# Optimization experiments

Hardware: AMD Instinct MI355X
Metric: run time of the kernel (lower is better)

## Reference

```python
import math
import jax
import jax.numpy as jnp
from jax import lax

D_MODEL = 1024
BATCH = 32
SEQ = 2048
DEPTH = 2
DEC_BATCH = 16
DEC_SEQ = 64
PAST_LEN = 1024

CHUNK = 64
N_MIXERS = 2
N_ATTN_LAYERS = (DEPTH + 1) // 2
N_SSM_LAYERS = DEPTH // 2
N_HEADS = 16
N_KV_HEADS = 4
HEAD_DIM = D_MODEL // N_HEADS
Q_PER_KV = N_HEADS // N_KV_HEADS
QKV_DIM = (N_HEADS + 2 * N_KV_HEADS) * HEAD_DIM
ROT_DIM = HEAD_DIM // 4
ROPE_THETA = 500000.0
WINDOW = 128
BAND_CHUNKS = WINDOW // CHUNK
GROUP_SIZE = 16
N_GROUPS = D_MODEL // GROUP_SIZE
STATE_DIM = 64
D_FF = 2816
CONV_WIDTH = 3
NORM_EPS = 1e-6
NEG_INF = -1e30


def rms_norm(x, g):
    x32 = x.astype(jnp.float32)
    y = x32 * lax.rsqrt(jnp.mean(x32 * x32, axis=-1, keepdims=True) + NORM_EPS) * g.astype(jnp.float32)
    return y.astype(x.dtype)


def partial_rope(x, pos):
    half = ROT_DIM // 2
    inv_freq = jnp.power(jnp.float32(ROPE_THETA), -jnp.arange(half, dtype=jnp.float32) * (2.0 / ROT_DIM))
    ang = pos.astype(jnp.float32)[:, None] * inv_freq[None, :]
    cos = jnp.cos(ang)[None, :, None, :]
    sin = jnp.sin(ang)[None, :, None, :]
    xf = x.astype(jnp.float32)
    x1 = xf[..., :half]
    x2 = xf[..., half:ROT_DIM]
    out = jnp.concatenate([x1 * cos - x2 * sin, x2 * cos + x1 * sin, xf[..., ROT_DIM:]], axis=-1)
    return out.astype(x.dtype)


def qkv_project(h, w_qkv, b_qkv, pos):
    b, t, _ = h.shape
    qkv = h @ w_qkv + b_qkv
    nq = N_HEADS * HEAD_DIM
    nk = N_KV_HEADS * HEAD_DIM
    q = qkv[..., :nq].reshape(b, t, N_HEADS, HEAD_DIM)
    k = qkv[..., nq:nq + nk].reshape(b, t, N_KV_HEADS, HEAD_DIM)
    v = qkv[..., nq + nk:].reshape(b, t, N_KV_HEADS, HEAD_DIM)
    return partial_rope(q, pos), partial_rope(k, pos), v


def sink_softmax(s, sink, mask=None):
    if mask is not None:
        s = jnp.where(mask, s, NEG_INF)
    m = jnp.maximum(jnp.max(s, axis=-1, keepdims=True), sink)
    p = jnp.exp(s - m)
    return p / (jnp.sum(p, axis=-1, keepdims=True) + jnp.exp(sink - m))


def attn_prompt(h, w_qkv, b_qkv, sinks, w_o, b_o):
    b, s_len, _ = h.shape
    n_c = s_len // CHUNK
    q, k, v = qkv_project(h, w_qkv, b_qkv, jnp.arange(s_len))
    qb = q.reshape(b, n_c, CHUNK, N_KV_HEADS, Q_PER_KV, HEAD_DIM)
    pad = ((0, 0), (BAND_CHUNKS * CHUNK, 0), (0, 0), (0, 0))
    kp = jnp.pad(k, pad).reshape(b, n_c + BAND_CHUNKS, CHUNK, N_KV_HEADS, HEAD_DIM)
    vp = jnp.pad(v, pad).reshape(b, n_c + BAND_CHUNKS, CHUNK, N_KV_HEADS, HEAD_DIM)
    kb = jnp.concatenate([kp[:, j:j + n_c] for j in range(BAND_CHUNKS + 1)], axis=2)
    vb = jnp.concatenate([vp[:, j:j + n_c] for j in range(BAND_CHUNKS + 1)], axis=2)
    sc = jnp.einsum('bnqhgd,bnkhd->bnhgqk', qb, kb).astype(jnp.float32) * (HEAD_DIM ** -0.5)
    key_pos = (jnp.arange(n_c)[:, None] - BAND_CHUNKS) * CHUNK + jnp.arange((BAND_CHUNKS + 1) * CHUNK)[None, :]
    mask = (key_pos >= 0)[None, :, None, None, None, :]
    sink = sinks.astype(jnp.float32).reshape(N_KV_HEADS, Q_PER_KV)[None, None, :, :, None, None]
    p = sink_softmax(sc, sink, mask)
    o = jnp.einsum('bnhgqk,bnkhd->bnqhgd', p.astype(vb.dtype), vb).reshape(b, s_len, D_MODEL)
    return o @ w_o + b_o, k[:, -WINDOW:], v[:, -WINDOW:]


def attn_sample(h, ck, cv, w_qkv, b_qkv, sinks, w_o, b_o):
    b, t, _ = h.shape
    q, k, v = qkv_project(h, w_qkv, b_qkv, PAST_LEN + jnp.arange(t))
    kk = jnp.concatenate([ck.astype(k.dtype), k], axis=1)
    vv = jnp.concatenate([cv.astype(v.dtype), v], axis=1)
    qg = q.reshape(b, t, N_KV_HEADS, Q_PER_KV, HEAD_DIM)
    sc = jnp.einsum('bqhgd,bkhd->bhgqk', qg, kk).astype(jnp.float32) * (HEAD_DIM ** -0.5)
    sink = sinks.astype(jnp.float32).reshape(N_KV_HEADS, Q_PER_KV)[None, :, :, None, None]
    p = sink_softmax(sc, sink)
    o = jnp.einsum('bhgqk,bkhd->bqhgd', p.astype(vv.dtype), vv).reshape(b, t, D_MODEL)
    w_rows = ck.shape[1]
    return o @ w_o + b_o, kk[:, -w_rows:], vv[:, -w_rows:]


def _affine_combine(e1, e2):
    ar1, ai1, br1, bi1 = e1
    ar2, ai2, br2, bi2 = e2
    return (ar2 * ar1 - ai2 * ai1,
            ar2 * ai1 + ai2 * ar1,
            ar2 * br1 - ai2 * bi1 + br2,
            ar2 * bi1 + ai2 * br1 + bi2)


def s5_discretize(lam_re, lam_im, log_dt, b_re, b_im):
    lr = lam_re.astype(jnp.float32)
    li = lam_im.astype(jnp.float32)
    dt = jnp.exp(log_dt.astype(jnp.float32))[:, None]
    mag = jnp.exp(lr * dt)
    lbar_re = mag * jnp.cos(li * dt)
    lbar_im = mag * jnp.sin(li * dt)
    nr = lbar_re - 1.0
    ni = lbar_im
    den = lr * lr + li * li
    cr = (nr * lr + ni * li) / den
    ci = (ni * lr - nr * li) / den
    br = b_re.astype(jnp.float32)
    bi = b_im.astype(jnp.float32)
    bbar_re = cr[..., None] * br - ci[..., None] * bi
    bbar_im = cr[..., None] * bi + ci[..., None] * br
    return lbar_re, lbar_im, bbar_re, bbar_im


def s5_mixer(h, h0_re, h0_im, lam_re, lam_im, log_dt, b_re, b_im, c_re, c_im, d_skip, w_glu, b_glu):
    b, t, _ = h.shape
    blk = min(t, CHUNK)
    n_blk = t // blk
    u = h.astype(jnp.float32).reshape(b, n_blk, blk, N_GROUPS, GROUP_SIZE).transpose(1, 0, 2, 3, 4)
    lr, li, bbr, bbi = s5_discretize(lam_re, lam_im, log_dt, b_re, b_im)
    cr = c_re.astype(jnp.float32)
    ci = c_im.astype(jnp.float32)

    def block(carry, u_blk):
        hr, hi = carry
        xr = jnp.einsum('blgi,gpi->blgp', u_blk, bbr)
        xi = jnp.einsum('blgi,gpi->blgp', u_blk, bbi)
        xr = xr.at[:, 0].add(lr * hr - li * hi)
        xi = xi.at[:, 0].add(lr * hi + li * hr)
        ar = jnp.broadcast_to(lr, xr.shape)
        ai = jnp.broadcast_to(li, xi.shape)
        _, _, sr, si = lax.associative_scan(_affine_combine, (ar, ai, xr, xi), axis=1)
        y = jnp.einsum('blgp,gip->blgi', sr, cr) - jnp.einsum('blgp,gip->blgi', si, ci)
        return (sr[:, -1], si[:, -1]), y

    (hr, hi), ys = lax.scan(block, (h0_re.astype(jnp.float32), h0_im.astype(jnp.float32)), u)
    y = ys.transpose(1, 0, 2, 3, 4).reshape(b, t, D_MODEL) + d_skip.astype(jnp.float32) * h.astype(jnp.float32)
    z = jax.nn.gelu(y).astype(h.dtype)
    ag = z @ w_glu + b_glu
    out = ag[..., :D_MODEL] * jax.nn.sigmoid(ag[..., D_MODEL:])
    return out, hr, hi


def conv_ffn(h, prev, w_up, conv_w, conv_b, w_down):
    t = h.shape[1]
    up = h @ w_up
    full = jnp.concatenate([prev.astype(up.dtype), up], axis=1)
    c = conv_b
    for j in range(CONV_WIDTH):
        c = c + conv_w[j] * full[:, j:j + t]
    y = (jax.nn.gelu(c[..., :D_FF]) * c[..., D_FF:]) @ w_down
    return y, full[:, -(CONV_WIDTH - 1):]


def setup_inputs(seed: int = 0) -> dict:
    key = jax.random.key(seed)
    ks = iter(jax.random.split(key, 40))
    f32 = jnp.float32

    def nrm(shape, scale=1.0):
        return jax.random.normal(next(ks), shape, f32) * scale

    na, ns = N_ATTN_LAYERS, N_SSM_LAYERS
    win_rows = min(WINDOW, PAST_LEN)
    lam_im = jnp.pi * jnp.arange(STATE_DIM, dtype=f32)[None, None, :] + nrm((ns, N_GROUPS, STATE_DIM), 0.01)
    return {
        'x_prompt': nrm((BATCH, SEQ, D_MODEL)),
        'x_sample': nrm((DEC_BATCH, DEC_SEQ, D_MODEL)),
        'cache_k': nrm((na, DEC_BATCH, win_rows, N_KV_HEADS, HEAD_DIM)),
        'cache_v': nrm((na, DEC_BATCH, win_rows, N_KV_HEADS, HEAD_DIM)),
        'state_ssm_re': nrm((ns, DEC_BATCH, N_GROUPS, STATE_DIM), 0.5),
        'state_ssm_im': nrm((ns, DEC_BATCH, N_GROUPS, STATE_DIM), 0.5),
        'cache_conv': nrm((DEPTH, DEC_BATCH, CONV_WIDTH - 1, 2 * D_FF)),
        'g_pre_mix': 1.0 + nrm((DEPTH, D_MODEL), 0.05),
        'g_post_mix': 1.0 + nrm((DEPTH, D_MODEL), 0.05),
        'g_pre_ffn': 1.0 + nrm((DEPTH, D_MODEL), 0.05),
        'g_post_ffn': 1.0 + nrm((DEPTH, D_MODEL), 0.05),
        'w_qkv': nrm((na, D_MODEL, QKV_DIM), D_MODEL ** -0.5),
        'b_qkv': nrm((na, QKV_DIM), 0.02),
        'attn_sinks': nrm((na, N_HEADS), 0.5),
        'w_o': nrm((na, D_MODEL, D_MODEL), D_MODEL ** -0.5),
        'b_o': nrm((na, D_MODEL), 0.02),
        'ssm_lam_re': -0.5 + nrm((ns, N_GROUPS, STATE_DIM), 0.01),
        'ssm_lam_im': lam_im,
        'ssm_log_dt': jax.random.uniform(next(ks), (ns, N_GROUPS), f32, math.log(1e-3), math.log(1e-1)),
        'ssm_b_re': nrm((ns, N_GROUPS, STATE_DIM, GROUP_SIZE), (2 * GROUP_SIZE) ** -0.5),
        'ssm_b_im': nrm((ns, N_GROUPS, STATE_DIM, GROUP_SIZE), (2 * GROUP_SIZE) ** -0.5),
        'ssm_c_re': nrm((ns, N_GROUPS, GROUP_SIZE, STATE_DIM), (2 * STATE_DIM) ** -0.5),
        'ssm_c_im': nrm((ns, N_GROUPS, GROUP_SIZE, STATE_DIM), (2 * STATE_DIM) ** -0.5),
        'ssm_d': nrm((ns, D_MODEL)),
        'w_glu': nrm((ns, D_MODEL, 2 * D_MODEL), D_MODEL ** -0.5),
        'b_glu': nrm((ns, 2 * D_MODEL), 0.02),
        'w_up': nrm((DEPTH, D_MODEL, 2 * D_FF), D_MODEL ** -0.5),
        'conv_w': nrm((DEPTH, CONV_WIDTH, 2 * D_FF), CONV_WIDTH ** -0.5),
        'conv_b': nrm((DEPTH, 2 * D_FF), 0.02),
        'w_down': nrm((DEPTH, D_FF, D_MODEL), D_FF ** -0.5),
    }


def reference(x_prompt, x_sample, cache_k, cache_v, state_ssm_re, state_ssm_im, cache_conv,
              g_pre_mix, g_post_mix, g_pre_ffn, g_post_ffn,
              w_qkv, b_qkv, attn_sinks, w_o, b_o,
              ssm_lam_re, ssm_lam_im, ssm_log_dt, ssm_b_re, ssm_b_im, ssm_c_re, ssm_c_im, ssm_d, w_glu, b_glu,
              w_up, conv_w, conv_b, w_down):
    xp, xs = x_prompt, x_sample
    bp = xp.shape[0]
    k_p, v_p, k_s, v_s = [], [], [], []
    re_p, im_p, re_s, im_s = [], [], [], []
    conv_p, conv_s = [], []
    for i in range(DEPTH):
        j = i // N_MIXERS
        hp = rms_norm(xp, g_pre_mix[i])
        hs = rms_norm(xs, g_pre_mix[i])
        if i % N_MIXERS == 0:
            mp, kpi, vpi = attn_prompt(hp, w_qkv[j], b_qkv[j], attn_sinks[j], w_o[j], b_o[j])
            ms, ksi, vsi = attn_sample(hs, cache_k[j], cache_v[j], w_qkv[j], b_qkv[j], attn_sinks[j], w_o[j], b_o[j])
            k_p.append(kpi)
            v_p.append(vpi)
            k_s.append(ksi)
            v_s.append(vsi)
        else:
            ssm_params = (ssm_lam_re[j], ssm_lam_im[j], ssm_log_dt[j], ssm_b_re[j], ssm_b_im[j],
                          ssm_c_re[j], ssm_c_im[j], ssm_d[j], w_glu[j], b_glu[j])
            h0 = jnp.zeros((bp, N_GROUPS, STATE_DIM), jnp.float32)
            mp, hrp, hip = s5_mixer(hp, h0, h0, *ssm_params)
            ms, hrs, his = s5_mixer(hs, state_ssm_re[j], state_ssm_im[j], *ssm_params)
            re_p.append(hrp)
            im_p.append(hip)
            re_s.append(hrs)
# ... rest of the reference not shown
```

## Files before the change

### kernel.hip

```cpp
#include <hip/hip_runtime.h>
#include <hip/hip_cooperative_groups.h>
#include <cstdio>
#include <cstdint>
namespace cg = cooperative_groups;

#define LAS __attribute__((address_space(3)))
typedef unsigned short bf16_t;
typedef short bf16x8 __attribute__((ext_vector_type(8)));
typedef short s16x4 __attribute__((ext_vector_type(4)));
typedef float f32x4 __attribute__((ext_vector_type(4)));
typedef float f32x16 __attribute__((ext_vector_type(16)));
typedef unsigned u32x4 __attribute__((ext_vector_type(4)));
typedef unsigned u32x2 __attribute__((ext_vector_type(2)));

constexpr int DM = 1024, NB = 32, SEQ = 2048, MP = NB * SEQ, DB = 16, DS = 64, MS = DB * DS, MT = MP + MS;
constexpr int QKVD = 1536, FF = 2816, FF2 = 5632, NSEG = MT / 64;
constexpr int KVROWS = MP + DB * 192;
constexpr float EPS = 1e-6f, LOG2E = 1.4426950408889634f, QSCALE = 0.125f * 1.4426950408889634f;
constexpr size_t O_Y = 0, O_KP = (size_t)MT * DM, O_VP = O_KP + (size_t)NB * 128 * 256, O_KS = O_VP + (size_t)NB * 128 * 256, O_VS = O_KS + (size_t)DB * 128 * 256,
                 O_REP = O_VS + (size_t)DB * 128 * 256, O_IMP = O_REP + NB * 4096, O_RES = O_IMP + NB * 4096, O_IMS = O_RES + DB * 4096,
                 O_CP = O_IMS + DB * 4096, O_CS = O_CP + (size_t)2 * NB * 2 * FF2, O_END = O_CS + (size_t)2 * DB * 2 * FF2;
constexpr size_t MiB = 1u << 20;
constexpr size_t WS_WQKV = 1 * MiB, WS_WO = 4 * MiB, WS_WGLU = 6 * MiB, WS_WUP = 10 * MiB, WS_WDN = 32 * MiB, WS_ROPE = 43 * MiB, WS_SS = 44 * MiB,
                 WS_A = 54 * MiB, WS_MB = 185 * MiB, WS_E = 316 * MiB, WS_G = 406 * MiB, WS_Q = WS_G, WS_K = WS_G + 132 * MiB, WS_V = WS_K + 34 * MiB, WS_END = WS_G + 358 * MiB;
static_assert(WS_WUP + (size_t)2 * FF2 * DM * 2 <= WS_WDN && WS_WDN + (size_t)2 * DM * FF * 2 <= WS_ROPE && WS_SS + (size_t)MT * 32 * 4 <= WS_A, "ws map 1");
static_assert(WS_A + (size_t)MT * DM * 2 <= WS_MB && WS_MB + (size_t)MT * DM * 2 <= WS_E && WS_E + (size_t)NSEG * 4 * FF2 * 4 <= WS_G, "ws map 2");
static_assert(WS_Q + (size_t)MT * DM * 2 <= WS_K && WS_K + (size_t)KVROWS * 256 * 2 <= WS_V && WS_V + (size_t)KVROWS * 256 * 2 <= WS_END && WS_G + (size_t)MT * FF * 2 <= WS_END, "ws map 3");

__device__ __forceinline__ unsigned cvt_pk_bf16(float lo, float hi) { unsigned r; asm volatile("v_cvt_pk_bf16_f32 %0, %1, %2" : "=v"(r) : "v"(lo), "v"(hi)); return r; }
__device__ __forceinline__ float bf2f(unsigned short b) { return __uint_as_float((unsigned)b << 16); }
__device__ __forceinline__ float gelu_tanh(float x) {
    const float x2 = x * x, u = x * (0.7978845608f + 0.0356774081f * x2);
    const float e = __builtin_amdgcn_exp2f(-2.885390082f * u);
    return x * __builtin_amdgcn_rcpf(1.0f + e);
}
__device__ __forceinline__ float sigmoid_f(float v) { return __builtin_amdgcn_rcpf(1.0f + __builtin_amdgcn_exp2f(-LOG2E * v)); }
__device__ __forceinline__ float wave_sum(float v) {
#pragma unroll
    for (int o = 1; o < 64; o <<= 1) v += __shfl_xor(v, o);
    return v;
}
// ... 305 lines not shown
__device__ __forceinline__ void transpose_item(const float* W, int K, int N, bf16_t* WT, int pair_half, LAS float* scr, int item, int lane) {
    const int nblk = N / 32, kb = item / nblk, nb = item % nblk, k0 = 64 * kb, n0 = 32 * nb;
#pragma unroll 8
    for (int i = 0; i < 32; ++i) { const int kk = 2 * i + (lane >> 5); scr[kk * 33 + (lane & 31)] = W[(size_t)(k0 + kk) * N + n0 + (lane & 31)]; }
    asm volatile("s_waitcnt lgkmcnt(0)" ::: "memory");
    int r0 = n0;
    if (pair_half > 0) { const int half = n0 / pair_half, c = n0 % pair_half; r0 = 256 * (c / 128) + 128 * half + (c % 128); }
    const int c = lane & 7;
#pragma unroll
    for (int j = 0; j < 4; ++j) { const int n = (lane >> 3) + 8 * j; const LAS float* s = scr + (8 * c) * 33 + n;
        u32x4 o; o.x = pk2(s[0 * 33], s[1 * 33]); o.y = pk2(s[2 * 33], s[3 * 33]); o.z = pk2(s[4 * 33], s[5 * 33]); o.w = pk2(s[6 * 33], s[7 * 33]);
        *(u32x4*)(WT + (size_t)(r0 + n) * K + k0 + 8 * c) = o; }
    asm volatile("s_waitcnt lgkmcnt(0)" ::: "memory");
}

template <bool HAS_M, bool HAS_NEXT>
__device__ __forceinline__ void row_pass(const float* xin, float* xout, const bf16_t* mrow, const float* ssrow, int nslots, const float* gpost, const float* gnext, bf16_t* arow, int lane) {
    f32x4 v[4];
#pragma unroll
    for (int j = 0; j < 4; ++j) v[j] = *((const f32x4*)xin + lane + 64 * j);
    if constexpr (HAS_M) {
        float s = (lane < nslots) ? ssrow[lane] : 0.f; s = wave_sum(s);
        const float rstd = 1.0f / sqrtf(s * (1.0f / DM) + EPS);
#pragma unroll
        for (int j = 0; j < 4; ++j) {
            const u32x2 mw = *((const u32x2*)mrow + lane + 64 * j); const f32x4 gp = *((const f32x4*)gpost + lane + 64 * j);
            v[j][0] += __uint_as_float(mw.x << 16) * rstd * gp[0]; v[j][1] += __uint_as_float(mw.x & 0xffff0000u) * rstd * gp[1];
            v[j][2] += __uint_as_float(mw.y << 16) * rstd * gp[2]; v[j][3] += __uint_as_float(mw.y & 0xffff0000u) * rstd * gp[3];
            *((f32x4*)xout + lane + 64 * j) = v[j];
        }
    }
    if constexpr (HAS_NEXT) {
        float s2 = 0.f;
#pragma unroll
        for (int j = 0; j < 4; ++j) s2 += (v[j][0] * v[j][0] + v[j][1] * v[j][1]) + (v[j][2] * v[j][2] + v[j][3] * v[j][3]);
        s2 = wave_sum(s2);
        const float rstd2 = 1.0f / sqrtf(s2 * (1.0f / DM) + EPS);
#pragma unroll
        for (int j = 0; j < 4; ++j) { const f32x4 gn = *((const f32x4*)gnext + lane + 64 * j);
            u32x2 w; w.x = cvt_pk_bf16(v[j][0] * rstd2 * gn[0], v[j][1] * rstd2 * gn[1]); w.y = cvt_pk_bf16(v[j][2] * rstd2 * gn[2], v[j][3] * rstd2 * gn[3]);
            *((u32x2*)arow + lane + 64 * j) = w; }
    }
}

__device__ __forceinline__ s16x4 vtr(LAS const unsigned char* p) { return __builtin_bit_cast(s16x4, __builtin_amdgcn_ds_read_tr16_b64_v4i16((LAS s16x4*)p)); }
__device__ __forceinline__ void attn_phase(LAS unsigned char* lds, const bf16_t* Qb, const bf16_t* Kb, const bf16_t* Vb, bf16_t* Ob, const float* sinks, int G, int blk) {
    const int tid = threadIdx.x, lane = tid & 63, w = __builtin_amdgcn_readfirstlane(tid >> 6), r32 = lane & 31, hi = lane >> 5;
    constexpr int KST = 144, VST = 192, KOFF = 0, VOFF = 192 * KST;
    constexpr int NUNITS = NB * 32 * 4 + DB * 4;
    for (int u = blk; u < NUNITS; u += G) {
        int qrow0, krow0, kb0, kvh;
        if (u < NB * 128) { const int b = u >> 7, rem = u & 127, c = rem >> 2; kvh = rem & 3; qrow0 = b * SEQ + c * 64; krow0 = qrow0 - 128; kb0 = c >= 2 ? 0 : 2 * (2 - c); }
        else { const int u2 = u - NB * 128, b = u2 >> 2; kvh = u2 & 3; qrow0 = MP + b * 64; krow0 = MP + b * 192; kb0 = 0; }
        __syncthreads();
#pragma unroll
        for (int i = 0; i < 3; ++i) { const int p = tid + 512 * i, row = p >> 3, ch = p & 7;
            if (row >= kb0 * 32) {
                const size_t go = (size_t)(krow0 + row) * 256 + kvh * 64 + ch * 8;
                const u32x4 kv = *(const u32x4*)(Kb + go), vv = *(const u32x4*)(Vb + go);
                *(LAS u32x4*)(lds + KOFF + row * KST + ch * 16) = kv; *(LAS u32x4*)(lds + VOFF + row * VST + ch * 16) = vv; } }
        const int hq = kvh * 4 + (w >> 1); const size_t qrow = (size_t)qrow0 + (w & 1) * 32 + r32;
        bf16x8 qf[4];
#pragma unroll
        for (int dk = 0; dk < 4; ++dk) qf[dk] = *(const bf16x8*)(Qb + qrow * DM + hq * 64 + dk * 16 + hi * 8);
        __syncthreads();
        f32x16 sc[6];
        float mx = -3.0e38f;
#pragma unroll
        for (int kb = 0; kb < 6; ++kb) {
            if (kb >= kb0) {
                f32x16 a = {};
#pragma unroll
                for (int dk = 0; dk < 4; ++dk) { const bf16x8 kf = *(const LAS bf16x8*)(lds + KOFF + (32 * kb + r32) * KST + (dk * 16 + hi * 8) * 2); a = __builtin_amdgcn_mfma_f32_32x32x16_bf16(kf, qf[dk], a, 0, 0, 0); }
#pragma unroll
                for (int r = 0; r < 16; ++r) mx = fmaxf(mx, a[r]);
                sc[kb] = a;
            }
        }
        mx = fmaxf(mx, __shfl_xor(mx, 32));
        const float sinkl = sinks[hq] * LOG2E; mx = fmaxf(mx, sinkl);
// ... 19 lines not shown
#pragma unroll
                    for (int db = 0; db < 2; ++db) {
                        LAS const unsigned char* vp = lds + vlane + (32 * kb + 16 * s) * VST + db * 64;
                        const s16x4 lo = vtr(vp), h4 = vtr(vp + 8 * VST);
                        const bf16x8 vf = (bf16x8){lo[0], lo[1], lo[2], lo[3], h4[0], h4[1], h4[2], h4[3]};
                        o[db] = __builtin_amdgcn_mfma_f32_32x32x16_bf16(vf, pf, o[db], 0, 0, 0);
                    }
                }
            }
        }
#pragma unroll
        for (int db = 0; db < 2; ++db)
#pragma unroll
            for (int rq = 0; rq < 4; ++rq) {
                u32x2 wv; wv.x = cvt_pk_bf16(o[db][4 * rq] * inv, o[db][4 * rq + 1] * inv); wv.y = cvt_pk_bf16(o[db][4 * rq + 2] * inv, o[db][4 * rq + 3] * inv);
                *(u32x2*)(Ob + qrow * DM + hq * 64 + 32 * db + 8 * rq + 4 * hi) = wv;
            }
    }
}

struct SsmP { const float *lam_re, *lam_im, *log_dt, *b_re, *b_im, *c_re, *c_im, *dsk, *st_re, *st_im; float *o_rep, *o_imp, *o_res, *o_ims; };
__device__ __forceinline__ void ssm_phase(LAS unsigned char* lds, const bf16_t* A3, bf16_t* Z, const SsmP P, int G, int blk) {
    const int tid = threadIdx.x, lane = tid & 63, w = __builtin_amdgcn_readfirstlane(tid >> 6), p = lane & 31, hi = lane >> 5;
    constexpr int IST = 72;
    LAS unsigned char* img = lds + w * (128 * IST);
    const bool samp = (w >= 4);
    const int nunits = samp ? (DB / 2) * 64 : (NB / 2) * 64, T = samp ? DS : SEQ;
    for (int uu = blk * 4 + (w & 3); uu < nunits; uu += G * 4) {
        const int bp = uu >> 6, g = uu & 63;
        const int rowbase0 = samp ? MP + (2 * bp) * DS : (2 * bp) * SEQ, bstride = T;
        const float dt = expf(P.log_dt[g]);
        float lbr[2], lbi[2], zr[2], zi[2], hr[2], hm[2];
#pragma unroll
// ... 18 lines not shown
        }
        const int ci = lane & 15, kg = lane >> 4;
        bf16x8 cfrag[4];
#pragma unroll
        for (int kb = 0; kb < 4; ++kb) {
            const float* cp = ((kb < 2) ? P.c_re : P.c_im) + ((size_t)(g * 16 + ci)) * 64 + 32 * (kb & 1) + 8 * kg; const float sg = (kb < 2) ? 1.f : -1.f;
            const f32x4 c0 = *(const f32x4*)cp, c1 = *(const f32x4*)(cp + 4);
            u32x4 wc_; wc_.x = cvt_pk_bf16(sg * c0[0], sg * c0[1]); wc_.y = cvt_pk_bf16(sg * c0[2], sg * c0[3]); wc_.z = cvt_pk_bf16(sg * c1[0], sg * c1[1]); wc_.w = cvt_pk_bf16(sg * c1[2], sg * c1[3]);
            cfrag[kb] = __builtin_bit_cast(bf16x8, wc_);
        }
        const f32x4 dsk4 = *(const f32x4*)(P.dsk + g * 16 + 4 * kg);
        const int hip = (p >> 2) & 1, jp = (p & 3) + 4 * (p >> 3);
        const bf16_t* uptr = A3 + ((size_t)(rowbase0 + hip * bstride + jp)) * DM + g * 16 + 8 * hi;
        const size_t yoff = ((size_t)(rowbase0 + ci)) * DM + g * 16 + 4 * kg; const size_t boff = (size_t)bstride * DM;
        const int nblk = T / 16;
        bf16x8 uf = *(const bf16x8*)uptr;
        u32x2 un0 = *(const u32x2*)(A3 + yoff), un1 = *(const u32x2*)(A3 + yoff + boff);
        for (int tb = 0; tb < nblk; ++tb) {
            const bf16x8 ucur = uf; const u32x2 uc0 = un0, uc1 = un1;
            if (tb + 1 < nblk) { uf = *(const bf16x8*)(uptr + (size_t)(tb + 1) * 16 * DM); un0 = *(const u32x2*)(A3 + yoff + (size_t)(tb + 1) * 16 * DM); un1 = *(const u32x2*)(A3 + yoff + boff + (size_t)(tb + 1) * 16 * DM); }
            f32x16 X[4];
#pragma unroll
            for (int cb = 0; cb < 4; ++cb) { f32x16 z = {}; X[cb] = __builtin_amdgcn_mfma_f32_32x32x16_bf16(ucur, bfrag[cb], z, 0, 0, 0); }
#pragma unroll
            for (int r = 0; r < 16; ++r) {
#pragma unroll
                for (int pp = 0; pp < 2; ++pp) {
                    const float nr = lbr[pp] * hr[pp] - lbi[pp] * hm[pp] + X[pp][r];
                    const float ni = lbr[pp] * hm[pp] + lbi[pp] * hr[pp] + X[2 + pp][r];
                    hr[pp] = nr; hm[pp] = ni; X[pp][r] = nr; X[2 + pp][r] = ni;
                }
            }
#pragma unroll
            for (int cb = 0; cb < 4; ++cb)
#pragma unroll
// ... 104 lines not shown
        if (r < I_GLU) { transpose_item(args.in[24], DM, 2 * DM, Wglu, DM, scr, r, lane); continue; } r -= I_GLU;
        if (r < 2 * I_UP) { const int l = r / I_UP; transpose_item(args.in[26] + (size_t)l * DM * FF2, DM, FF2, Wup + (size_t)l * FF2 * DM, FF, scr, r % I_UP, lane); continue; } r -= 2 * I_UP;
        { const int l = r / I_DN; transpose_item(args.in[29] + (size_t)l * FF * DM, FF, DM, Wdn + (size_t)l * DM * FF, 0, scr, r % I_DN, lane); }
    }
    for (int i = blk * 512 + tid; i < SEQ * 8; i += G * 512) { const int pos = i >> 3, f = i & 7; const float inv_freq = powf(500000.0f, -(float)f * 0.125f); const float ang = (float)pos * inv_freq;
        rope[pos * 16 + f] = cosf(ang); rope[pos * 16 + 8 + f] = sinf(ang); }
    for (int i = blk * 512 + tid; i < DB * 128 * 64; i += G * 512) {
        const int b = i / (128 * 64), rem = i % (128 * 64), row = rem >> 6, c4 = (rem & 63) * 4;
        const f32x4 kv = *(const f32x4*)(args.in[2] + ((size_t)(b * 128 + row)) * 256 + c4), vv = *(const f32x4*)(args.in[3] + ((size_t)(b * 128 + row)) * 256 + c4);
        u32x2 kw, vw; kw.x = cvt_pk_bf16(kv[0], kv[1]); kw.y = cvt_pk_bf16(kv[2], kv[3]); vw.x = cvt_pk_bf16(vv[0], vv[1]); vw.y = cvt_pk_bf16(vv[2], vv[3]);
        const size_t krow = (size_t)MP + b * 192 + row;
        *(u32x2*)(Kbuf + krow * 256 + c4) = kw; *(u32x2*)(Vbuf + krow * 256 + c4) = vw;
        if (row >= 64) { *(f32x4*)(out + O_KS + ((size_t)(b * 128 + row - 64)) * 256 + c4) = kv; *(f32x4*)(out + O_VS + ((size_t)(b * 128 + row - 64)) * 256 + c4) = vv; }
    }
    for (int m = gw; m < MT; m += NGW) { const float* xr = (m < MP) ? args.in[0] + (size_t)m * DM : args.in[1] + (size_t)(m - MP) * DM;
        row_pass<false, true>(xr, nullptr, nullptr, nullptr, 0, nullptr, args.in[7], Abuf + (size_t)m * DM, lane); }
}
template <bool HAS_NEXT>
__device__ __forceinline__ void phase_rows(const float* x_prompt, const float* x_sample, bool from_input, float* out, const bf16_t* Mbuf, const float* ss, int nslots, const float* gpost, const float* gnext, bf16_t* Abuf, int gw, int NGW, int lane) {
    for (int m = gw; m < MT; m += NGW) {
        const float* xr = from_input ? ((m < MP) ? x_prompt + (size_t)m * DM : x_sample + (size_t)(m - MP) * DM) : out + (size_t)m * DM;
        row_pass<true, HAS_NEXT>(xr, out + (size_t)m * DM, Mbuf + (size_t)m * DM, ss + (size_t)m * 32, nslots, gpost, gnext, HAS_NEXT ? Abuf + (size_t)m * DM : nullptr, lane);
    }
}
__device__ __forceinline__ void phase_up(LAS unsigned char* lds, const bf16_t* Abuf, const bf16_t* Wup_l, bf16_t* Gbuf, float* Ebuf, const float* cw, const float* cb, int G, int blk) {
    pg8::Gemm g{Abuf, Wup_l, MT, FF2, DM}; pg8::StaticOrder S; S.init(MT, FF2, G, blk);
    pg8::EpiUp E{Gbuf, Ebuf, cw, cb};
    pg8::gemm_phase<pg8::EpiUp, true, true>(lds, g, S, E);
}
__device__ __forceinline__ void phase_down(LAS unsigned char* lds, const bf16_t* Gbuf, const bf16_t* Wdn_l, bf16_t* Mbuf, float* ss, int G, int blk) {
    pg8::Gemm g{Gbuf, Wdn_l, MT, DM, FF}; pg8::StaticOrder S; S.init(MT, DM, G, blk);
    pg8::EpiPlainSS E{Mbuf, nullptr, ss};
    pg8::gemm_phase<pg8::EpiPlainSS, true, true>(lds, g, S, E);
}
__device__ __forceinline__ void phase_fix(const float* Ebuf, bf16_t* Gbuf, const float* cw, const float* cb, const float* cc, float* out, int l, int G, int blk, int tid) {
    for (int i = blk * 512 + tid; i < NSEG * 2 * (FF / 4); i += G * 512) {
        const int ri = i / (FF / 4), c4 = (i % (FF / 4)) * 4, seg = ri >> 1, j = ri & 1;
// ... 22 lines not shown
        *(f32x4*)o = v;
    }
}

__global__ void __launch_bounds__(512, 2) fwd_kernel(Args args) {
    extern __shared__ __attribute__((aligned(16))) unsigned char lds_raw[];
    LAS unsigned char* lds = (LAS unsigned char*)lds_raw;
    const int tid = threadIdx.x, lane = tid & 63, wave = __builtin_amdgcn_readfirstlane(tid >> 6);
    const int G = gridDim.x, blk = blockIdx.x;
    const int gw = blk * 8 + wave, NGW = G * 8;
    unsigned char* ws = args.ws; float* out = args.out;
    const float* x_prompt = args.in[0]; const float* x_sample = args.in[1];
    bf16_t* Wqkv = (bf16_t*)(ws + WS_WQKV); bf16_t* Wo = (bf16_t*)(ws + WS_WO); bf16_t* Wglu = (bf16_t*)(ws + WS_WGLU); bf16_t* Wup = (bf16_t*)(ws + WS_WUP); bf16_t* Wdn = (bf16_t*)(ws + WS_WDN);
    float* rope = (float*)(ws + WS_ROPE); float* ss = (float*)(ws + WS_SS);
    bf16_t* Abuf = (bf16_t*)(ws + WS_A); bf16_t* Mbuf = (bf16_t*)(ws + WS_MB); float* Ebuf = (float*)(ws + WS_E); bf16_t* Gbuf = (bf16_t*)(ws + WS_G);
    bf16_t* Qbuf = (bf16_t*)(ws + WS_Q); bf16_t* Kbuf = (bf16_t*)(ws + WS_K); bf16_t* Vbuf = (bf16_t*)(ws + WS_V);


    const int lo = args.ph_lo, hi_ = args.ph_hi;
    volatile LAS unsigned* misc = (volatile LAS unsigned*)(lds + 131072 + 1024);
    if (tid < 2) misc[tid] = 0u;
    __syncthreads();
    XcdBarrier xbar; xbar.bar = (unsigned*)ws; xbar.x = 0; xbar.st = nullptr;
    if (args.coop) xbar = xcd_barrier_post((unsigned*)ws, misc);
    if (args.coop == 2) cg::this_grid().sync();
#define IN(k) (lo <= (k) && (k) < hi_)
#define SEAM(k) do { if (args.coop && (k) + 1 < hi_) xcd_barrier(xbar); } while (0)
#define REP(k) _Pragma("unroll") for (int rep_ = 0; rep_ <= ((PROBE_REPMASK >> (k)) & 1); ++rep_)
    if (IN(0)) { REP(0) { phase_prologue(lds, args, ws, out, G, blk, wave, lane, tid); } SEAM(0); }
    if (IN(1)) { REP(1) {
        pg8::Gemm g{Abuf, Wqkv, MT, QKVD, DM}; pg8::StaticOrder S; S.init(MT, QKVD, G, blk);
        pg8::EpiQKV E{Qbuf, Kbuf, Vbuf, args.in[12], rope, out + O_KP, out + O_VP, out + O_KS, out + O_VS};
        pg8::gemm_phase<pg8::EpiQKV, true, true>(lds, g, S, E); } SEAM(1); }
    if (IN(2)) { REP(2) { attn_phase(lds, Qbuf, Kbuf, Vbuf, Qbuf, args.in[13], G, blk); } SEAM(2); }
    if (IN(3)) { REP(3) {
        pg8::Gemm g{Qbuf, Wo, MT, DM, DM}; pg8::StaticOrder S; S.init(MT, DM, G, blk);
        pg8::EpiPlainSS E{Mbuf, args.in[15], ss};
        pg8::gemm_phase<pg8::EpiPlainSS, true, true>(lds, g, S, E); } SEAM(3); }
    if (IN(4)) { REP(4) { phase_rows<true>(x_prompt, x_sample, true, out, Mbuf, ss, 16, args.in[8], args.in[9], Abuf, gw, NGW, lane); } SEAM(4); }
    if (IN(5)) { REP(5) { phase_up(lds, Abuf, Wup, Gbuf, Ebuf, args.in[27], args.in[28], G, blk); } SEAM(5); }
    if (IN(6)) { REP(6) { phase_fix(Ebuf, Gbuf, args.in[27], args.in[28], args.in[6], out, 0, G, blk, tid); } SEAM(6); }
    if (IN(7)) { REP(7) { phase_down(lds, Gbuf, Wdn, Mbuf, ss, G, blk); } SEAM(7); }
    if (IN(8)) { REP(8) { phase_rows<true>(x_prompt, x_sample, false, out, Mbuf, ss, 16, args.in[10], args.in[7] + DM, Abuf, gw, NGW, lane); } SEAM(8); }
    if (IN(9)) { REP(9) {
        SsmP P{args.in[16], args.in[17], args.in[18], args.in[19], args.in[20], args.in[21], args.in[22], args.in[23], args.in[4], args.in[5], out + O_REP, out + O_IMP, out + O_RES, out + O_IMS};
        ssm_phase(lds, Abuf, Qbuf, P, G, blk); } SEAM(9); }
    if (IN(10)) { REP(10) {
        pg8::Gemm g{Qbuf, Wglu, MT, 2 * DM, DM}; pg8::StaticOrder S; S.init(MT, 2 * DM, G, blk);
        pg8::EpiGlu E{Mbuf, args.in[25], ss};
        pg8::gemm_phase<pg8::EpiGlu, true, true>(lds, g, S, E); } SEAM(10); }
    if (IN(11)) { REP(11) { phase_rows<true>(x_prompt, x_sample, false, out, Mbuf, ss, 32, args.in[8] + DM, args.in[9] + DM, Abuf, gw, NGW, lane); } SEAM(11); }
    if (IN(12)) { REP(12) { phase_up(lds, Abuf, Wup + (size_t)FF2 * DM, Gbuf, Ebuf, args.in[27] + (size_t)3 * FF2, args.in[28] + FF2, G, blk); } SEAM(12); }
    if (IN(13)) { REP(13) { phase_fix(Ebuf, Gbuf, args.in[27] + (size_t)3 * FF2, args.in[28] + FF2, args.in[6] + (size_t)DB * 2 * FF2, out, 1, G, blk, tid); } SEAM(13); }
    if (IN(14)) { REP(14) { phase_down(lds, Gbuf, Wdn + (size_t)DM * FF, Mbuf, ss, G, blk); } SEAM(14); }
    if (IN(15)) { REP(15) { phase_rows<false>(x_prompt, x_sample, false, out, Mbuf, ss, 16, args.in[10] + DM, nullptr, nullptr, gw, NGW, lane); } }
#undef IN
#undef SEAM
#undef REP
}

extern "C" void kernel_launch(void* const* d_in, const int* in_sizes, int n_in, void* d_out, int out_size, void* d_ws, size_t ws_size, hipStream_t stream) {
    static int grid = 0;
    if (grid == 0) {
        if (n_in != 30 || (size_t)out_size != O_END || ws_size < WS_END) { fprintf(stderr, "kernel_launch: unexpected shapes: n_in %d out %d ws %zu (need out %zu ws %zu)\n", n_in, out_size, ws_size, (size_t)O_END, (size_t)WS_END); grid = -1; return; }
        int dev = 0, cus = 0, per_cu = 0;
        hipGetDevice(&dev); hipDeviceGetAttribute(&cus, hipDeviceAttributeMultiprocessorCount, dev);
        if (hipFuncSetAttribute((const void*)fwd_kernel, hipFuncAttributeMaxDynamicSharedMemorySize, LDS_BYTES) != hipSuccess) { fprintf(stderr, "kernel_launch: hipFuncSetAttribute failed\n"); grid = -1; return; }
        if (hipOccupancyMaxActiveBlocksPerMultiprocessor(&per_cu, (const void*)fwd_kernel, 512, LDS_BYTES) != hipSuccess || per_cu < 1) { fprintf(stderr, "kernel_launch: occupancy query says %d\n", per_cu); per_cu = 1; }
        (void)hipGetLastError();
        grid = cus * 1;
// ... 16 lines not shown
```

Baseline: 4.298 ms.

## Keep residual in bf16, prefetch attention units, stage attention output, deepen SSM prefetch

```diff
diff --git a/kernel.hip b/kernel.hip
--- a/kernel.hip
+++ b/kernel.hip
@@ -22,9 +22,10 @@
                  O_CP = O_IMS + DB * 4096, O_CS = O_CP + (size_t)2 * NB * 2 * FF2, O_END = O_CS + (size_t)2 * DB * 2 * FF2;
 constexpr size_t MiB = 1u << 20;
 constexpr size_t WS_WQKV = 1 * MiB, WS_WO = 4 * MiB, WS_WGLU = 6 * MiB, WS_WUP = 10 * MiB, WS_WDN = 32 * MiB, WS_ROPE = 43 * MiB, WS_SS = 44 * MiB,
-                 WS_A = 54 * MiB, WS_MB = 185 * MiB, WS_E = 316 * MiB, WS_G = 406 * MiB, WS_Q = WS_G, WS_K = WS_G + 132 * MiB, WS_V = WS_K + 34 * MiB, WS_END = WS_G + 358 * MiB;
+                 WS_A = 54 * MiB, WS_MB = 185 * MiB, WS_E = 316 * MiB, WS_G = 406 * MiB, WS_Q = WS_G, WS_K = WS_G + 132 * MiB, WS_V = WS_K + 34 * MiB, WS_X16 = WS_G + 358 * MiB, WS_END = WS_X16 + 131 * MiB;
 static_assert(WS_WUP + (size_t)2 * FF2 * DM * 2 <= WS_WDN && WS_WDN + (size_t)2 * DM * FF * 2 <= WS_ROPE && WS_SS + (size_t)MT * 32 * 4 <= WS_A, "ws map 1");
 static_assert(WS_A + (size_t)MT * DM * 2 <= WS_MB && WS_MB + (size_t)MT * DM * 2 <= WS_E && WS_E + (size_t)NSEG * 4 * FF2 * 4 <= WS_G, "ws map 2");
+static_assert(WS_X16 + (size_t)MT * DM * 2 <= WS_END, "ws map 4");
 static_assert(WS_Q + (size_t)MT * DM * 2 <= WS_K && WS_K + (size_t)KVROWS * 256 * 2 <= WS_V && WS_V + (size_t)KVROWS * 256 * 2 <= WS_END && WS_G + (size_t)MT * FF * 2 <= WS_END, "ws map 3");
 
 __device__ __forceinline__ unsigned cvt_pk_bf16(float lo, float hi) { unsigned r; asm volatile("v_cvt_pk_bf16_f32 %0, %1, %2" : "=v"(r) : "v"(lo), "v"(hi)); return r; }
@@ -360,11 +361,14 @@
     asm volatile("s_waitcnt lgkmcnt(0)" ::: "memory");
 }
 
-template <bool HAS_M, bool HAS_NEXT>
-__device__ __forceinline__ void row_pass(const float* xin, float* xout, const bf16_t* mrow, const float* ssrow, int nslots, const float* gpost, const float* gnext, bf16_t* arow, int lane) {
+template <bool HAS_M, bool HAS_NEXT, bool XIN_F32, bool XOUT_F32>
+__device__ __forceinline__ void row_pass(const void* xin, void* xout, const bf16_t* mrow, const float* ssrow, int nslots, const float* gpost, const float* gnext, bf16_t* arow, int lane) {
     f32x4 v[4];
 #pragma unroll
-    for (int j = 0; j < 4; ++j) v[j] = *((const f32x4*)xin + lane + 64 * j);
+    for (int j = 0; j < 4; ++j) {
+        if constexpr (XIN_F32) v[j] = *((const f32x4*)xin + lane + 64 * j);
+        else { const u32x2 xw = *((const u32x2*)xin + lane + 64 * j); v[j][0] = __uint_as_float(xw.x << 16); v[j][1] = __uint_as_float(xw.x & 0xffff0000u); v[j][2] = __uint_as_float(xw.y << 16); v[j][3] = __uint_as_float(xw.y & 0xffff0000u); }
+    }
     if constexpr (HAS_M) {
         float s = (lane < nslots) ? ssrow[lane] : 0.f; s = wave_sum(s);
         const float rstd = 1.0f / sqrtf(s * (1.0f / DM) + EPS);
@@ -373,7 +377,8 @@
             const u32x2 mw = *((const u32x2*)mrow + lane + 64 * j); const f32x4 gp = *((const f32x4*)gpost + lane + 64 * j);
             v[j][0] += __uint_as_float(mw.x << 16) * rstd * gp[0]; v[j][1] += __uint_as_float(mw.x & 0xffff0000u) * rstd * gp[1];
             v[j][2] += __uint_as_float(mw.y << 16) * rstd * gp[2]; v[j][3] += __uint_as_float(mw.y & 0xffff0000u) * rstd * gp[3];
-            *((f32x4*)xout + lane + 64 * j) = v[j];
+            if constexpr (XOUT_F32) *((f32x4*)xout + lane + 64 * j) = v[j];
+            else { u32x2 w; w.x = cvt_pk_bf16(v[j][0], v[j][1]); w.y = cvt_pk_bf16(v[j][2], v[j][3]); *((u32x2*)xout + lane + 64 * j) = w; }
         }
     }
     if constexpr (HAS_NEXT) {
@@ -390,26 +395,35 @@
 }
 
 __device__ __forceinline__ s16x4 vtr(LAS const unsigned char* p) { return __builtin_bit_cast(s16x4, __builtin_amdgcn_ds_read_tr16_b64_v4i16((LAS s16x4*)p)); }
+__device__ __forceinline__ void attn_unit_coords(int u, int& qrow0, int& krow0, int& kb0, int& kvh) {
+    if (u < NB * 128) { const int b = u >> 7, rem = u & 127, c = rem >> 2; kvh = rem & 3; qrow0 = b * SEQ + c * 64; krow0 = qrow0 - 128; kb0 = c >= 2 ? 0 : 2 * (2 - c); }
+    else { const int u2 = u - NB * 128, b = u2 >> 2; kvh = u2 & 3; qrow0 = MP + b * 64; krow0 = MP + b * 192; kb0 = 0; }
+}
 __device__ __forceinline__ void attn_phase(LAS unsigned char* lds, const bf16_t* Qb, const bf16_t* Kb, const bf16_t* Vb, bf16_t* Ob, const float* sinks, int G, int blk) {
     const int tid = threadIdx.x, lane = tid & 63, w = __builtin_amdgcn_readfirstlane(tid >> 6), r32 = lane & 31, hi = lane >> 5;
-    constexpr int KST = 144, VST = 192, KOFF = 0, VOFF = 192 * KST;
+    constexpr int KST = 144, VST = 192, KOFF = 0, VOFF = 192 * KST, OOFF = VOFF + 192 * VST, OST = 136;
     constexpr int NUNITS = NB * 32 * 4 + DB * 4;
+    LAS unsigned char* ostage = lds + OOFF + w * (32 * OST);
+    u32x4 kreg[3], vreg[3]; bf16x8 qnext[4];
+    int qrow0 = 0, krow0 = 0, kb0 = 0, kvh = 0;
+#define ATTN_LOAD(UU) do { int q0_, k0_, b0_, h0_; attn_unit_coords((UU), q0_, k0_, b0_, h0_); \
+        _Pragma("unroll") for (int i = 0; i < 3; ++i) { const int p_ = tid + 512 * i, row_ = p_ >> 3, ch_ = p_ & 7; \
+            if (row_ >= b0_ * 32) { const size_t go_ = (size_t)(k0_ + row_) * 256 + h0_ * 64 + ch_ * 8; kreg[i] = *(const u32x4*)(Kb + go_); vreg[i] = *(const u32x4*)(Vb + go_); } } \
+        { const size_t qr_ = (size_t)q0_ + (w & 1) * 32 + r32; const int hq_ = h0_ * 4 + (w >> 1); \
+          _Pragma("unroll") for (int dk = 0; dk < 4; ++dk) qnext[dk] = *(const bf16x8*)(Qb + qr_ * DM + hq_ * 64 + dk * 16 + hi * 8); } } while (0)
+    if (blk < NUNITS) ATTN_LOAD(blk);
     for (int u = blk; u < NUNITS; u += G) {
-        int qrow0, krow0, kb0, kvh;
-        if (u < NB * 128) { const int b = u >> 7, rem = u & 127, c = rem >> 2; kvh = rem & 3; qrow0 = b * SEQ + c * 64; krow0 = qrow0 - 128; kb0 = c >= 2 ? 0 : 2 * (2 - c); }
-        else { const int u2 = u - NB * 128, b = u2 >> 2; kvh = u2 & 3; qrow0 = MP + b * 64; krow0 = MP + b * 192; kb0 = 0; }
+        attn_unit_coords(u, qrow0, krow0, kb0, kvh);
         __syncthreads();
 #pragma unroll
         for (int i = 0; i < 3; ++i) { const int p = tid + 512 * i, row = p >> 3, ch = p & 7;
-            if (row >= kb0 * 32) {
-                const size_t go = (size_t)(krow0 + row) * 256 + kvh * 64 + ch * 8;
-                const u32x4 kv = *(const u32x4*)(Kb + go), vv = *(const u32x4*)(Vb + go);
-                *(LAS u32x4*)(lds + KOFF + row * KST + ch * 16) = kv; *(LAS u32x4*)(lds + VOFF + row * VST + ch * 16) = vv; } }
-        const int hq = kvh * 4 + (w >> 1); const size_t qrow = (size_t)qrow0 + (w & 1) * 32 + r32;
+            if (row >= kb0 * 32) { *(LAS u32x4*)(lds + KOFF + row * KST + ch * 16) = kreg[i]; *(LAS u32x4*)(lds + VOFF + row * VST + ch * 16) = vreg[i]; } }
         bf16x8 qf[4];
 #pragma unroll
-        for (int dk = 0; dk < 4; ++dk) qf[dk] = *(const bf16x8*)(Qb + qrow * DM + hq * 64 + dk * 16 + hi * 8);
+        for (int dk = 0; dk < 4; ++dk) qf[dk] = qnext[dk];
+        const int hq = kvh * 4 + (w >> 1); const size_t qrowb = (size_t)qrow0 + (w & 1) * 32;
         __syncthreads();
+        if (u + G < NUNITS) ATTN_LOAD(u + G);
         f32x16 sc[6];
         float mx = -3.0e38f;
 #pragma unroll
@@ -459,9 +473,17 @@
 #pragma unroll
             for (int rq = 0; rq < 4; ++rq) {
                 u32x2 wv; wv.x = cvt_pk_bf16(o[db][4 * rq] * inv, o[db][4 * rq + 1] * inv); wv.y = cvt_pk_bf16(o[db][4 * rq + 2] * inv, o[db][4 * rq + 3] * inv);
-                *(u32x2*)(Ob + qrow * DM + hq * 64 + 32 * db + 8 * rq + 4 * hi) = wv;
-            }
-    }
+                *(LAS u32x2*)(ostage + r32 * OST + (32 * db + 8 * rq + 4 * hi) * 2) = wv;
+            }
+        asm volatile("s_waitcnt lgkmcnt(0)" ::: "memory");
+#pragma unroll
+        for (int i = 0; i < 4; ++i) { const int row = i * 8 + (lane >> 3), ch = lane & 7;
+            const u32x2 a = *(const LAS u32x2*)(ostage + row * OST + ch * 16), b = *(const LAS u32x2*)(ostage + row * OST + ch * 16 + 8);
+            u32x4 v; v.x = a.x; v.y = a.y; v.z = b.x; v.w = b.y;
+            *(u32x4*)(Ob + (qrowb + row) * DM + hq * 64 + ch * 8) = v; }
+        asm volatile("s_waitcnt lgkmcnt(0)" ::: "memory");
+    }
+#undef ATTN_LOAD
 }
 
 struct SsmP { const float *lam_re, *lam_im, *log_dt, *b_re, *b_im, *c_re, *c_im, *dsk, *st_re, *st_im; float *o_rep, *o_imp, *o_res, *o_ims; };
@@ -510,11 +532,14 @@
         const bf16_t* uptr = A3 + ((size_t)(rowbase0 + hip * bstride + jp)) * DM + g * 16 + 8 * hi;
         const size_t yoff = ((size_t)(rowbase0 + ci)) * DM + g * 16 + 4 * kg; const size_t boff = (size_t)bstride * DM;
         const int nblk = T / 16;
-        bf16x8 uf = *(const bf16x8*)uptr;
-        u32x2 un0 = *(const u32x2*)(A3 + yoff), un1 = *(const u32x2*)(A3 + yoff + boff);
+        bf16x8 ufA = *(const bf16x8*)uptr, ufB = *(const bf16x8*)(uptr + (size_t)16 * DM), ufC = *(const bf16x8*)(uptr + (size_t)32 * DM);
+        u32x2 unA0 = *(const u32x2*)(A3 + yoff), unA1 = *(const u32x2*)(A3 + yoff + boff);
+        u32x2 unB0 = *(const u32x2*)(A3 + yoff + (size_t)16 * DM), unB1 = *(const u32x2*)(A3 + yoff + boff + (size_t)16 * DM);
+        u32x2 unC0 = *(const u32x2*)(A3 + yoff + (size_t)32 * DM), unC1 = *(const u32x2*)(A3 + yoff + boff + (size_t)32 * DM);
         for (int tb = 0; tb < nblk; ++tb) {
-            const bf16x8 ucur = uf; const u32x2 uc0 = un0, uc1 = un1;
-            if (tb + 1 < nblk) { uf = *(const bf16x8*)(uptr + (size_t)(tb + 1) * 16 * DM); un0 = *(const u32x2*)(A3 + yoff + (size_t)(tb + 1) * 16 * DM); un1 = *(const u32x2*)(A3 + yoff + boff + (size_t)(tb + 1) * 16 * DM); }
+            const bf16x8 ucur = ufA; const u32x2 uc0 = unA0, uc1 = unA1;
+            ufA = ufB; unA0 = unB0; unA1 = unB1; ufB = ufC; unB0 = unC0; unB1 = unC1;
+            if (tb + 3 < nblk) { ufC = *(const bf16x8*)(uptr + (size_t)(tb + 3) * 16 * DM); unC0 = *(const u32x2*)(A3 + yoff + (size_t)(tb + 3) * 16 * DM); unC1 = *(const u32x2*)(A3 + yoff + boff + (size_t)(tb + 3) * 16 * DM); }
             f32x16 X[4];
 #pragma unroll
             for (int cb = 0; cb < 4; ++cb) { f32x16 z = {}; X[cb] = __builtin_amdgcn_mfma_f32_32x32x16_bf16(ucur, bfrag[cb], z, 0, 0, 0); }
@@ -649,13 +674,15 @@
         if (row >= 64) { *(f32x4*)(out + O_KS + ((size_t)(b * 128 + row - 64)) * 256 + c4) = kv; *(f32x4*)(out + O_VS + ((size_t)(b * 128 + row - 64)) * 256 + c4) = vv; }
     }
     for (int m = gw; m < MT; m += NGW) { const float* xr = (m < MP) ? args.in[0] + (size_t)m * DM : args.in[1] + (size_t)(m - MP) * DM;
-        row_pass<false, true>(xr, nullptr, nullptr, nullptr, 0, nullptr, args.in[7], Abuf + (size_t)m * DM, lane); }
-}
-template <bool HAS_NEXT>
-__device__ __forceinline__ void phase_rows(const float* x_prompt, const float* x_sample, bool from_input, float* out, const bf16_t* Mbuf, const float* ss, int nslots, const float* gpost, const float* gnext, bf16_t* Abuf, int gw, int NGW, int lane) {
+        row_pass<false, true, true, true>(xr, nullptr, nullptr, nullptr, 0, nullptr, args.in[7], Abuf + (size_t)m * DM, lane); }
+}
+template <int MODE>
+__device__ __forceinline__ void phase_rows(const float* x_prompt, const float* x_sample, bf16_t* X16, float* out, const bf16_t* Mbuf, const float* ss, int nslots, const float* gpost, const float* gnext, bf16_t* Abuf, int gw, int NGW, int lane) {
     for (int m = gw; m < MT; m += NGW) {
-        const float* xr = from_input ? ((m < MP) ? x_prompt + (size_t)m * DM : x_sample + (size_t)(m - MP) * DM) : out + (size_t)m * DM;
-        row_pass<true, HAS_NEXT>(xr, out + (size_t)m * DM, Mbuf + (size_t)m * DM, ss + (size_t)m * 32, nslots, gpost, gnext, HAS_NEXT ? Abuf + (size_t)m * DM : nullptr, lane);
+        if constexpr (MODE == 0) { const float* xr = (m < MP) ? x_prompt + (size_t)m * DM : x_sample + (size_t)(m - MP) * DM;
+            row_pass<true, true, true, false>(xr, X16 + (size_t)m * DM, Mbuf + (size_t)m * DM, ss + (size_t)m * 32, nslots, gpost, gnext, Abuf + (size_t)m * DM, lane); }
+        else if constexpr (MODE == 1) row_pass<true, true, false, false>(X16 + (size_t)m * DM, X16 + (size_t)m * DM, Mbuf + (size_t)m * DM, ss + (size_t)m * 32, nslots, gpost, gnext, Abuf + (size_t)m * DM, lane);
+        else row_pass<true, false, false, true>(X16 + (size_t)m * DM, out + (size_t)m * DM, Mbuf + (size_t)m * DM, ss + (size_t)m * 32, nslots, gpost, nullptr, nullptr, lane);
     }
 }
 __device__ __forceinline__ void phase_up(LAS unsigned char* lds, const bf16_t* Abuf, const bf16_t* Wup_l, bf16_t* Gbuf, float* Ebuf, const float* cw, const float* cb, int G, int blk) {
@@ -708,6 +735,7 @@
     bf16_t* Wqkv = (bf16_t*)(ws + WS_WQKV); bf16_t* Wo = (bf16_t*)(ws + WS_WO); bf16_t* Wglu = (bf16_t*)(ws + WS_WGLU); bf16_t* Wup = (bf16_t*)(ws + WS_WUP); bf16_t* Wdn = (bf16_t*)(ws + WS_WDN);
     float* rope = (float*)(ws + WS_ROPE); float* ss = (float*)(ws + WS_SS);
     bf16_t* Abuf = (bf16_t*)(ws + WS_A); bf16_t* Mbuf = (bf16_t*)(ws + WS_MB); float* Ebuf = (float*)(ws + WS_E); bf16_t* Gbuf = (bf16_t*)(ws + WS_G);
+    bf16_t* X16 = (bf16_t*)(ws + WS_X16);
     bf16_t* Qbuf = (bf16_t*)(ws + WS_Q); bf16_t* Kbuf = (bf16_t*)(ws + WS_K); bf16_t* Vbuf = (bf16_t*)(ws + WS_V);
 
 
@@ -726,16 +754,16 @@
         pg8::Gemm g{Abuf, Wqkv, MT, QKVD, DM}; pg8::StaticOrder S; S.init(MT, QKVD, G, blk);
         pg8::EpiQKV E{Qbuf, Kbuf, Vbuf, args.in[12], rope, out + O_KP, out + O_VP, out + O_KS, out + O_VS};
         pg8::gemm_phase<pg8::EpiQKV, true, true>(lds, g, S, E); } SEAM(1); }
-    if (IN(2)) { REP(2) { attn_phase(lds, Qbuf, Kbuf, Vbuf, Qbuf, args.in[13], G, blk); } SEAM(2); }
+    if (IN(2)) { REP(2) { attn_phase(lds, Qbuf, Kbuf, Vbuf, Abuf, args.in[13], G, blk); } SEAM(2); }
     if (IN(3)) { REP(3) {
-        pg8::Gemm g{Qbuf, Wo, MT, DM, DM}; pg8::StaticOrder S; S.init(MT, DM, G, blk);
+        pg8::Gemm g{Abuf, Wo, MT, DM, DM}; pg8::StaticOrder S; S.init(MT, DM, G, blk);
         pg8::EpiPlainSS E{Mbuf, args.in[15], ss};
         pg8::gemm_phase<pg8::EpiPlainSS, true, true>(lds, g, S, E); } SEAM(3); }
-    if (IN(4)) { REP(4) { phase_rows<true>(x_prompt, x_sample, true, out, Mbuf, ss, 16, args.in[8], args.in[9], Abuf, gw, NGW, lane); } SEAM(4); }
+    if (IN(4)) { REP(4) { phase_rows<0>(x_prompt, x_sample, X16, out, Mbuf, ss, 16, args.in[8], args.in[9], Abuf, gw, NGW, lane); } SEAM(4); }
     if (IN(5)) { REP(5) { phase_up(lds, Abuf, Wup, Gbuf, Ebuf, args.in[27], args.in[28], G, blk); } SEAM(5); }
     if (IN(6)) { REP(6) { phase_fix(Ebuf, Gbuf, args.in[27], args.in[28], args.in[6], out, 0, G, blk, tid); } SEAM(6); }
     if (IN(7)) { REP(7) { phase_down(lds, Gbuf, Wdn, Mbuf, ss, G, blk); } SEAM(7); }
-    if (IN(8)) { REP(8) { phase_rows<true>(x_prompt, x_sample, false, out, Mbuf, ss, 16, args.in[10], args.in[7] + DM, Abuf, gw, NGW, lane); } SEAM(8); }
+    if (IN(8)) { REP(8) { phase_rows<1>(x_prompt, x_sample, X16, out, Mbuf, ss, 16, args.in[10], args.in[7] + DM, Abuf, gw, NGW, lane); } SEAM(8); }
     if (IN(9)) { REP(9) {
         SsmP P{args.in[16], args.in[17], args.in[18], args.in[19], args.in[20], args.in[21], args.in[22], args.in[23], args.in[4], args.in[5], out + O_REP, out + O_IMP, out + O_RES, out + O_IMS};
         ssm_phase(lds, Abuf, Qbuf, P, G, blk); } SEAM(9); }
@@ -743,11 +771,11 @@
         pg8::Gemm g{Qbuf, Wglu, MT, 2 * DM, DM}; pg8::StaticOrder S; S.init(MT, 2 * DM, G, blk);
         pg8::EpiGlu E{Mbuf, args.in[25], ss};
         pg8::gemm_phase<pg8::EpiGlu, true, true>(lds, g, S, E); } SEAM(10); }
-    if (IN(11)) { REP(11) { phase_rows<true>(x_prompt, x_sample, false, out, Mbuf, ss, 32, args.in[8] + DM, args.in[9] + DM, Abuf, gw, NGW, lane); } SEAM(11); }
+    if (IN(11)) { REP(11) { phase_rows<1>(x_prompt, x_sample, X16, out, Mbuf, ss, 32, args.in[8] + DM, args.in[9] + DM, Abuf, gw, NGW, lane); } SEAM(11); }
     if (IN(12)) { REP(12) { phase_up(lds, Abuf, Wup + (size_t)FF2 * DM, Gbuf, Ebuf, args.in[27] + (size_t)3 * FF2, args.in[28] + FF2, G, blk); } SEAM(12); }
     if (IN(13)) { REP(13) { phase_fix(Ebuf, Gbuf, args.in[27] + (size_t)3 * FF2, args.in[28] + FF2, args.in[6] + (size_t)DB * 2 * FF2, out, 1, G, blk, tid); } SEAM(13); }
     if (IN(14)) { REP(14) { phase_down(lds, Gbuf, Wdn + (size_t)DM * FF, Mbuf, ss, G, blk); } SEAM(14); }
-    if (IN(15)) { REP(15) { phase_rows<false>(x_prompt, x_sample, false, out, Mbuf, ss, 16, args.in[10] + DM, nullptr, nullptr, gw, NGW, lane); } }
+    if (IN(15)) { REP(15) { phase_rows<2>(x_prompt, x_sample, X16, out, Mbuf, ss, 16, args.in[10] + DM, nullptr, nullptr, gw, NGW, lane); } }
 #undef IN
 #undef SEAM
 #undef REP
```

Result: faster. 4.181 ms (-2.7%).
